# Kernel tuning notes

Measured on AMD Instinct MI355X. Metric: run time of the kernel, lower is better.

The kernel has to match this reference:

```python
"""Hybrid streaming-encoder trunk: DEPTH post-norm (DeepNorm) layers, each a single
mixer sub-layer made of three parallel head groups that read the same residual
stream through ONE combined input projection and write through ONE output
projection:
  A  gated linear attention (GLA, low-rank data-dependent decay, chunk-wise state)
  B  differential softmax attention (two maps, learned lambda, per-head RMSNorm)
  C  DSA-style sparse attention: lightweight relu indexer -> top-k key selection ->
     gathered latent (MLA / multi-query form) attention
Every branch output is multiplied by a SiLU gate path of its own width.
All mixing is chunk-causal with CHUNK = 64 (a frame sees its own chunk and all
earlier chunks). No positional encoding.
Inputs : x (BATCH, SEQ, D_MODEL) float32 plus per-layer parameters stacked on a
         leading DEPTH axis.
Output : (BATCH, SEQ, D_MODEL)
"""
import math
import jax, jax.numpy as jnp
from jax import lax

D_MODEL = 4096
BATCH = 1
SEQ = 16384
DEPTH = 4

CHUNK = 64
Q_BLOCK = 128
D_MIX = D_MODEL

GLA_HEADS = 4
GLA_DV = D_MIX // 2 // GLA_HEADS
GLA_DK = GLA_DV // 2
GLA_GATE_RANK = 16
GLA_TAU = 16.0

DIFF_HEADS = 4
DIFF_DV = D_MIX // 4 // DIFF_HEADS
DIFF_DQK = DIFF_DV // 2

SPA_HEADS = 8
SPA_DV = D_MIX // 4 // SPA_HEADS
SPA_LAT = 256
IDX_HEADS = 16
IDX_DIM = 64
IDX_TOPK_MAX = 256

LN_EPS = 1e-5
RMS_EPS = 1e-6

IN_WIDTHS = (
    GLA_HEADS * GLA_DK,
    GLA_HEADS * GLA_DK,
    GLA_HEADS * GLA_DV,
    GLA_GATE_RANK,
    GLA_HEADS * GLA_DV,
    DIFF_HEADS * 2 * DIFF_DQK,
    DIFF_HEADS * 2 * DIFF_DQK,
    DIFF_HEADS * DIFF_DV,
    DIFF_HEADS * DIFF_DV,
    SPA_HEADS * SPA_LAT,
    SPA_LAT,
    IDX_HEADS * IDX_DIM,
    IDX_DIM,
    IDX_HEADS,
    SPA_HEADS * SPA_DV,
)
N_IN = sum(IN_WIDTHS)


def _split_points():
    pts, acc = [], 0
    for w in IN_WIDTHS[:-1]:
        acc += w
        pts.append(acc)
    return pts


def _layernorm(x, g, b):
    xf = x.astype(jnp.float32)
    mu = jnp.mean(xf, axis=-1, keepdims=True)
    var = jnp.mean(jnp.square(xf - mu), axis=-1, keepdims=True)
    y = (xf - mu) * lax.rsqrt(var + LN_EPS) * g.astype(jnp.float32) + b.astype(jnp.float32)
    return y.astype(x.dtype)


def _rmsnorm(x, g):
    xf = x.astype(jnp.float32)
    y = xf * lax.rsqrt(jnp.mean(jnp.square(xf), axis=-1, keepdims=True) + RMS_EPS) * g.astype(jnp.float32)
    return y.astype(x.dtype)


def _to_blocks(t, nb):
    b = t.shape[0]
    return jnp.moveaxis(t.reshape(b, nb, Q_BLOCK, *t.shape[2:]), 1, 0)


def _gla(q, k, v, a_lr, w_gate2, b_gate, norm_g):
    """Chunk-causal GLA: every frame of chunk c reads the gated state after chunk c.
    S_t = diag(alpha_t) S_{t-1} + k_t v_t^T,  alpha_t = sigmoid(x W1 W2 + b)^(1/tau)."""
    f32 = jnp.float32
    bsz, s, _ = q.shape
    nc = s // CHUNK
    shp_k = (bsz, nc, CHUNK, GLA_HEADS, GLA_DK)
    q = q.astype(f32).reshape(shp_k) * (GLA_DK ** -0.5)
    k = k.astype(f32).reshape(shp_k)
    v = v.astype(f32).reshape(bsz, nc, CHUNK, GLA_HEADS, GLA_DV)
    z = (a_lr @ w_gate2 + b_gate).astype(f32)
    log_a = (jax.nn.log_sigmoid(z) / GLA_TAU).reshape(shp_k)
    cum = jnp.cumsum(log_a, axis=2)
    total = cum[:, :, -1]
    k_dec = k * jnp.exp(total[:, :, None] - cum)

    def step(state, inp):
        q_c, k_c, v_c, tot_c = inp
        state = jnp.exp(tot_c)[..., None] * state + jnp.einsum('bchk,bchv->bhkv', k_c, v_c)
        o_c = jnp.einsum('bchk,bhkv->bchv', q_c, state)
        return state, o_c

    xs = (jnp.moveaxis(q, 1, 0), jnp.moveaxis(k_dec, 1, 0), jnp.moveaxis(v, 1, 0), jnp.moveaxis(total, 1, 0))
    s0 = jnp.zeros((bsz, GLA_HEADS, GLA_DK, GLA_DV), f32)
    _, o = lax.scan(step, s0, xs)
    o = jnp.moveaxis(o, 0, 1).reshape(bsz, s, GLA_HEADS, GLA_DV)
    o = _rmsnorm(o, norm_g)
    return o.reshape(bsz, s, GLA_HEADS * GLA_DV)


def _diff_attn(q, k, v, lam_params, norm_g, lam_init):
    """Differential attention with block-causal chunk mask, 128-query blocks."""
    bsz, s, _ = q.shape
    nb = s // Q_BLOCK
    q = q.reshape(bsz, s, DIFF_HEADS, 2, DIFF_DQK)
    k = k.reshape(bsz, s, DIFF_HEADS, 2, DIFF_DQK)
    v = v.reshape(bsz, s, DIFF_HEADS, DIFF_DV)
    lp = lam_params.astype(jnp.float32)
    lam = jnp.exp(jnp.sum(lp[0] * lp[1])) - jnp.exp(jnp.sum(lp[2] * lp[3])) + lam_init
    k_chunk = jnp.arange(s) // CHUNK
    scale = DIFF_DQK ** -0.5

    def block(args):
        q_blk, i = args
        q_chunk = (i * Q_BLOCK + jnp.arange(Q_BLOCK)) // CHUNK
        mask = k_chunk[None, :] <= q_chunk[:, None]
        sc = jnp.einsum('bqhmd,bkhmd->bhmqk', q_blk, k).astype(jnp.float32) * scale
        p = jax.nn.softmax(jnp.where(mask, sc, -jnp.inf), axis=-1)
        a = p[:, :, 0] - lam * p[:, :, 1]
        return jnp.einsum('bhqk,bkhd->bqhd', a.astype(v.dtype), v)

    o = lax.map(block, (_to_blocks(q, nb), jnp.arange(nb)))
    o = jnp.moveaxis(o, 0, 1).reshape(bsz, s, DIFF_HEADS, DIFF_DV)
    o = _rmsnorm(o, norm_g) * (1.0 - lam_init)
    return o.reshape(bsz, s, DIFF_HEADS * DIFF_DV)


def _sparse_attn(q, c_kv, iq, ik, iw, kv_norm_g, ik_ln_g, ik_ln_b, w_uv):
    """Indexer I[t,s] = sum_h w[t,h] relu(q_idx[t,h].k_idx[s]); keep top-k chunk-admissible
    keys per query, gather their latent vectors, multi-query attention in latent space,
    per-head value up-projection."""
    bsz, s, _ = q.shape
    nb = s // Q_BLOCK
    topk = min(IDX_TOPK_MAX, s // 4)
    c = _rmsnorm(c_kv, kv_norm_g)
    ik = _layernorm(ik, ik_ln_g, ik_ln_b)
    q = q.reshape(bsz, s, SPA_HEADS, SPA_LAT)
    iq = iq.reshape(bsz, s, IDX_HEADS, IDX_DIM)
    iw = iw.astype(jnp.float32) * (IDX_HEADS ** -0.5)
    k_chunk = jnp.arange(s) // CHUNK

    def block(args):
        q_blk, iq_blk, iw_blk, i = args
        q_chunk = (i * Q_BLOCK + jnp.arange(Q_BLOCK)) // CHUNK
        admissible = k_chunk[None, :] <= q_chunk[:, None]
        rel = jax.nn.relu(jnp.einsum('bqhd,bsd->bqhs', iq_blk, ik).astype(jnp.float32)) * (IDX_DIM ** -0.5)
        score = jnp.einsum('bqhs,bqh->bqs', rel, iw_blk)
        score = jnp.where(admissible[None], score, -jnp.inf)
        _, idx = lax.top_k(score, topk)
        valid = k_chunk[idx] <= q_chunk[None, :, None]
        c_sel = jax.vmap(lambda cb, ib: cb[ib])(c, idx)
        sc = jnp.einsum('bqhd,bqkd->bqhk', q_blk, c_sel).astype(jnp.float32) * (SPA_LAT ** -0.5)
        p = jax.nn.softmax(jnp.where(valid[:, :, None, :], sc, -jnp.inf), axis=-1).astype(c.dtype)
        o_lat = jnp.einsum('bqhk,bqkd->bqhd', p, c_sel)
        return jnp.einsum('bqhd,hde->bqhe', o_lat, w_uv)

    o = lax.map(block, (_to_blocks(q, nb), _to_blocks(iq, nb), _to_blocks(iw, nb), jnp.arange(nb)))
    o = jnp.moveaxis(o, 0, 1)
    return o.reshape(bsz, s, SPA_HEADS * SPA_DV)


def setup_inputs(seed: int = 0) -> dict:
    key = jax.random.key(seed)
    ks = jax.random.split(key, 16)
    f32 = jnp.float32
    beta = (8.0 * DEPTH) ** -0.25
    nrm = lambda k, shp, sc: jax.random.normal(k, shp, f32) * sc
    return {
        "x": nrm(ks[0], (BATCH, SEQ, D_MODEL), 1.0),
        "w_in": nrm(ks[1], (DEPTH, D_MODEL, N_IN), D_MODEL ** -0.5),
        "w_out": nrm(ks[2], (DEPTH, D_MIX, D_MODEL), beta * D_MIX ** -0.5),
        "gla_w_gate2": nrm(ks[3], (DEPTH, GLA_GATE_RANK, GLA_HEADS * GLA_DK), GLA_GATE_RANK ** -0.5),
        "gla_b_gate": nrm(ks[4], (DEPTH, GLA_HEADS * GLA_DK), 0.1),
        "gla_norm_g": 1.0 + nrm(ks[5], (DEPTH, GLA_DV), 0.02),
        "diff_lambda": nrm(ks[6], (DEPTH, 4, DIFF_DQK), 0.1),
        "diff_norm_g": 1.0 + nrm(ks[7], (DEPTH, DIFF_DV), 0.02),
        "spa_kv_norm_g": 1.0 + nrm(ks[8], (DEPTH, SPA_LAT), 0.02),
        "spa_ik_ln_g": 1.0 + nrm(ks[9], (DEPTH, IDX_DIM), 0.02),
        "spa_ik_ln_b": nrm(ks[10], (DEPTH, IDX_DIM), 0.02),
        "spa_w_uv": nrm(ks[11], (DEPTH, SPA_HEADS, SPA_LAT, SPA_DV), SPA_LAT ** -0.5),
        "post_ln_g": 1.0 + nrm(ks[12], (DEPTH, D_MODEL), 0.02),
        "post_ln_b": nrm(ks[13], (DEPTH, D_MODEL), 0.02),
    }


def reference(x, w_in, w_out, gla_w_gate2, gla_b_gate, gla_norm_g, diff_lambda, diff_norm_g,
              spa_kv_norm_g, spa_ik_ln_g, spa_ik_ln_b, spa_w_uv, post_ln_g, post_ln_b):
    alpha = (2.0 * DEPTH) ** 0.25
    pts = _split_points()
    for l in range(DEPTH):
        h = x @ w_in[l]
        (aq, ak, av, aa, ag, bq, bk, bv, bg, cq, ckv, ciq, cik, ciw, cg) = jnp.split(h, pts, axis=-1)
        o_a = _gla(aq, ak, av, aa, gla_w_gate2[l], gla_b_gate[l], gla_norm_g[l])
        o_a = (o_a.astype(jnp.float32) * jax.nn.silu(ag.astype(jnp.float32))).astype(x.dtype)
        lam_init = 0.8 - 0.6 * math.exp(-0.3 * l)
        o_b = _diff_attn(bq, bk, bv, diff_lambda[l], diff_norm_g[l], lam_init)
        o_b = (o_b.astype(jnp.float32) * jax.nn.silu(bg.astype(jnp.float32))).astype(x.dtype)
        o_c = _sparse_attn(cq, ckv, ciq, cik, ciw, spa_kv_norm_g[l], spa_ik_ln_g[l], spa_ik_ln_b[l], spa_w_uv[l])
        o_c = (o_c.astype(jnp.float32) * jax.nn.silu(cg.astype(jnp.float32))).astype(x.dtype)
        y = jnp.concatenate([o_a, o_b, o_c], axis=-1) @ w_out[l]
        x = _layernorm(alpha * x + y, post_ln_g[l], post_ln_b[l])
    return x
```

## Files before the change

kernel.hip:

```cpp
#include <hip/hip_runtime.h>
#include <cstdio>
#include <cstdint>

#define GAS __attribute__((address_space(1)))
#define LAS __attribute__((address_space(3)))
typedef unsigned short bf16_t;
typedef short s16x4 __attribute__((ext_vector_type(4)));
typedef float f32x16 __attribute__((ext_vector_type(16)));
typedef unsigned u32x2 __attribute__((ext_vector_type(2)));
typedef GAS unsigned gu32;

__device__ __forceinline__ int hw_lane() { int r; asm volatile("v_mbcnt_lo_u32_b32 %0, -1, 0\n\tv_mbcnt_hi_u32_b32 %0, -1, %0" : "=v"(r)); return r; }

constexpr int SEQ = 16384, DM = 4096, DEPTH = 4, NIN = 14688, NPAD = 14848;
constexpr int CHUNK = 64, NCHUNK = SEQ / CHUNK;
constexpr int C_AQ = 0, C_AK = 1024, C_AV = 2048, C_AG = 4096, C_BQ = 6144, C_BK = 7168, C_BV = 8192, C_BG = 9216, C_CQ = 10240,
              C_CKV = 12288, C_CIQ = 12544, C_CG = 13568, C_CIK = 14592, C_AA = 14656, C_CIW = 14672;
__host__ __device__ __forceinline__ int srccol(int n) {
    if (n < 4096) return n;
    if (n < 6144) return n + 16;
    if (n < 13568) return n + 16;
    if (n < 14592) return n + 96;
    if (n < 14656) return n - 1008;
    if (n < 14672) return n - 10560;
// ... 658 lines not shown
              *(u32x4*)(B_O(F) + (size_t)t * DM + hd * 512 + 8 * lane) = o; }
      } }
    { const float* g = diff_g + (size_t)l * 256;
      const f32x4 g4 = *(const f32x4*)(g + 4 * lane); const float post = 1.f - lam_init;
      for (int u0 = gw; u0 < SEQ * 4; u0 += 2 * NGW) {
          f32x4 d[2]; u32x2 gr[2]; float ss[2];
#pragma unroll
          for (int k = 0; k < 2; ++k) { const int u = u0 + k * NGW, t = u >> 2, hd = u & 3;
              const float* src = B_OD(F) + (size_t)t * 2048 + hd * 512 + 4 * lane;
              const f32x4 a0 = *(const f32x4*)src, a1 = *(const f32x4*)(src + 256);
              gr[k] = *(const u32x2*)(B_H(F) + (size_t)t * NPAD + C_BG + hd * 256 + 4 * lane);
              d[k] = a0 - a1 * lam;
              ss[k] = (d[k][0] * d[k][0] + d[k][1] * d[k][1]) + (d[k][2] * d[k][2] + d[k][3] * d[k][3]); }
          wave_sum2(ss[0], ss[1]);
#pragma unroll
          for (int k = 0; k < 2; ++k) { const int u = u0 + k * NGW, t = u >> 2, hd = u & 3;
              const float rs = rsqrtf(ss[k] * (1.f / 256.f) + 1e-6f) * post;
              u32x2 o;
              o.x = cvtpk_c(d[k][0] * rs * g4[0] * silu(bflo(gr[k].x)), d[k][1] * rs * g4[1] * silu(bfhi(gr[k].x)));
              o.y = cvtpk_c(d[k][2] * rs * g4[2] * silu(bflo(gr[k].y)), d[k][3] * rs * g4[3] * silu(bfhi(gr[k].y)));
              *(u32x2*)(B_O(F) + (size_t)t * DM + 2048 + hd * 256 + 4 * lane) = o; }
      } }
}

__device__ __forceinline__ void ln_phase(Frame& F, int l, const float* ln_g, const float* ln_b, float* outp, bool dry) {
    int lane_ = hw_lane(); asm volatile("" : "+v"(lane_));
    const int gw = F.vcu * NWAVES + F.wave, NGW = F.G * NWAVES, lane = lane_;
    const float* g = ln_g + (size_t)l * DM; const float* b = ln_b + (size_t)l * DM;
    float* dst = dry ? B_OA(F) : ((l == DEPTH - 1) ? outp : B_XF(F));
    for (int t = gw; t < SEQ; t += NGW) {
        const f32x4* xr = (const f32x4*)(B_XF(F) + (size_t)t * DM) + lane;
        f32x4 v[16]; float s = 0.f;
#pragma unroll
        for (int j = 0; j < 16; ++j) { v[j] = xr[64 * j]; s += (v[j][0] + v[j][1]) + (v[j][2] + v[j][3]); }
        const float mean = wave_sum(s) * (1.f / DM); float s2 = 0.f;
#pragma unroll
        for (int j = 0; j < 16; ++j) { v[j] = v[j] - mean; s2 += (v[j][0] * v[j][0] + v[j][1] * v[j][1]) + (v[j][2] * v[j][2] + v[j][3] * v[j][3]); }
        const float rstd = rsqrtf(wave_sum(s2) * (1.f / DM) + 1e-5f);
        f32x4* orow = (f32x4*)(dst + (size_t)t * DM) + lane;
        u32x2* brow = (u32x2*)(B_XB(F) + (size_t)t * DM) + lane;
#pragma unroll
        for (int j = 0; j < 16; ++j) {
            const f32x4 gg = *((const f32x4*)g + lane + 64 * j), bb = *((const f32x4*)b + lane + 64 * j);
            const f32x4 y = v[j] * rstd * gg + bb;
            orow[64 * j] = y;
            u32x2 w; w.x = cvtpk_c(y[0], y[1]); w.y = cvtpk_c(y[2], y[3]); brow[64 * j] = w;
        }
    }
}
namespace gla {
constexpr int KD_ROW = 144, Q_ROW = 528, V_ROW = 144;
constexpr int L_KD = 0, L_Q = L_KD + 256 * KD_ROW, L_V = L_Q + 64 * Q_ROW, L_DEC = L_V + 128 * V_ROW, L_END = L_DEC + 1024;
}
static_assert(gla::L_END <= MISC_OFF, "GLA LDS map");
__device__ __forceinline__ void gla_unit(Frame& F, int unit) {
    using namespace gla;
    int tid_ = (F.wave * 64 + hw_lane()); asm volatile("" : "+v"(tid_));
    const int tid = tid_, lane = tid & 63, c16 = lane & 15, g = lane >> 4, wave = F.wave;
    const int head = unit >> 2, blk = unit & 3;
    const int dv0 = 128 * blk + 16 * wave;
    LAS unsigned char* lds = F.lds;
    f32x4 S[16];
#pragma unroll
    for (int T = 0; T < 16; ++T) S[T] = (f32x4){0.f, 0.f, 0.f, 0.f};
    const bf16_t* kd_g = B_KDT(F) + (size_t)head * 256 * 64 + (size_t)tid * 8;
    const bf16_t* q_g = B_H(F) + (size_t)(tid >> 5) * NPAD + C_AQ + head * 256 + (tid & 31) * 8;
    const bf16_t* v_g = B_VT(F) + ((size_t)head * 512 + 128 * blk) * 64 + (size_t)tid * 8;
    const float* d_g = B_DEC(F) + head * 256 + (tid & 63) * 4;
    const int kd_w = (tid >> 3) * KD_ROW + (tid & 7) * 16;
    const int q_w = (tid >> 5) * Q_ROW + (tid & 31) * 16;
    const int v_w = (tid >> 3) * V_ROW + (tid & 7) * 16;
    u32x4 skd[4], sq[4], sv[2]; f32x4 sd;
#define GLA_LOAD(c_) do { _Pragma("unroll") for (int i = 0; i < 4; ++i) skd[i] = *(const u32x4*)(kd_g + (size_t)(c_) * 1024 * 64 + i * 4096); \
        _Pragma("unroll") for (int i = 0; i < 4; ++i) sq[i] = *(const u32x4*)(q_g + (size_t)(64 * (c_) + 16 * i) * NPAD);                        \
        _Pragma("unroll") for (int i = 0; i < 2; ++i) sv[i] = *(const u32x4*)(v_g + (size_t)(c_) * 2048 * 64 + i * 4096);                        \
        if (tid < 64) sd = *(const f32x4*)(d_g + (size_t)(c_) * 1024); } while (0)
#define GLA_WRITE() do { _Pragma("unroll") for (int i = 0; i < 4; ++i) *(LAS u32x4*)(lds + L_KD + kd_w + i * 64 * KD_ROW) = skd[i];            \
        _Pragma("unroll") for (int i = 0; i < 4; ++i) *(LAS u32x4*)(lds + L_Q + q_w + i * 16 * Q_ROW) = sq[i];                                   \
        _Pragma("unroll") for (int i = 0; i < 2; ++i) *(LAS u32x4*)(lds + L_V + v_w + i * 64 * V_ROW) = sv[i];                                   \
        if (tid < 64) *(LAS f32x4*)(lds + L_DEC + tid * 16) = sd; } while (0)
    const int a_rd = L_KD + c16 * KD_ROW + 16 * g;
    const int b_rd = L_V + (16 * wave + c16) * V_ROW + 16 * g;
    const int q_rd = L_Q + c16 * Q_ROW + 8 * g;
    const int d_rd = L_DEC + 16 * g;
    float* o_l = B_OA(F) + (size_t)(4 * g) * 2048 + head * 512 + dv0 + c16;
    GLA_LOAD(0);
    __syncthreads();
    GLA_WRITE();
    for (int c = 0; c < NCHUNK; ++c) {
        __syncthreads();
        if (c + 1 < NCHUNK) GLA_LOAD(c + 1);
        const bf16x8 vb0 = *(const LAS bf16x8*)(lds + b_rd), vb1 = *(const LAS bf16x8*)(lds + b_rd + 64);
#pragma unroll
        for (int T4 = 0; T4 < 4; ++T4) {
            bf16x8 a[4][2]; f32x4 d4[4];
#pragma unroll
            for (int i = 0; i < 4; ++i) { const int T = 4 * T4 + i;
                a[i][0] = *(const LAS bf16x8*)(lds + a_rd + T * 16 * KD_ROW); a[i][1] = *(const LAS bf16x8*)(lds + a_rd + T * 16 * KD_ROW + 64);
                d4[i] = *(const LAS f32x4*)(lds + d_rd + 64 * T); }
#pragma unroll
            for (int i = 0; i < 4; ++i) { const int T = 4 * T4 + i;
                f32x4 acc = (f32x4){0.f, 0.f, 0.f, 0.f};
                acc = MFMA16(a[i][0], vb0, acc); acc = MFMA16(a[i][1], vb1, acc);
                S[T] = S[T] * d4[i] + acc; }
        }
        bf16x8 sb[8];
#pragma unroll
        for (int s = 0; s < 8; ++s) sb[s] = pack8f(S[2 * s][0], S[2 * s][1], S[2 * s][2], S[2 * s][3], S[2 * s + 1][0], S[2 * s + 1][1], S[2 * s + 1][2], S[2 * s + 1][3]);
#pragma unroll
        for (int tt = 0; tt < 4; ++tt) {
            u32x2 ql[8], qh[8];
#pragma unroll
            for (int s = 0; s < 8; ++s) { ql[s] = *(const LAS u32x2*)(lds + q_rd + tt * 16 * Q_ROW + 64 * s); qh[s] = *(const LAS u32x2*)(lds + q_rd + tt * 16 * Q_ROW + 64 * s + 32); }
            f32x4 acc = (f32x4){0.f, 0.f, 0.f, 0.f};
#pragma unroll
            for (int s = 0; s < 8; ++s) { const u32x4 aw = {ql[s].x, ql[s].y, qh[s].x, qh[s].y}; acc = MFMA16(__builtin_bit_cast(bf16x8, aw), sb[s], acc); }
            float* op = o_l + (size_t)(64 * c + 16 * tt) * 2048;
#pragma unroll
            for (int r = 0; r < 4; ++r) op[(size_t)r * 2048] = acc[r] * 0.0625f;
        }
        __syncthreads();
        if (c + 1 < NCHUNK) GLA_WRITE();
    }
#undef GLA_LOAD
#undef GLA_WRITE
}
__device__ __forceinline__ unsigned f2key(float s) { const unsigned b = __float_as_uint(s); return b ^ ((b >> 31) ? 0xFFFFFFFFu : 0x80000000u); }
__device__ __forceinline__ unsigned half_of(unsigned long long b, int hh) { return hh ? (unsigned)(b >> 32) : (unsigned)b; }
template <int EPL, int NB>
__device__ __forceinline__ void compactK(LAS unsigned* cv, int& cnt, unsigned& thr, int lane32, int hh) {
    unsigned k[EPL];
#pragma unroll
    for (int i = 0; i < EPL; ++i) { const int e = lane32 + 32 * i; const unsigned v = cv[e]; k[i] = (e < cnt) ? v : 0u; }
    unsigned T = 0u;
    for (int b = 31; b >= 32 - NB; --b) {
        const unsigned cand = T | (1u << b); int clo = 0, chi = 0;
#pragma unroll
        for (int i = 0; i < EPL; ++i) { const unsigned long long m = __ballot(k[i] >= cand); clo += __popc((unsigned)m); chi += __popc((unsigned)(m >> 32)); }
        if ((hh ? chi : clo) >= 256) T = cand;
        if (NB == 32 && clo == 256 && chi == 256) break;
    }
    const unsigned ltm = (1u << lane32) - 1u;
    int kept = 0;
#pragma unroll
    for (int i = 0; i < EPL; ++i) {
        const bool keep = (k[i] >= T) && (k[i] != 0u);
        const unsigned mk = half_of(__ballot(keep), hh);
        const int pos = kept + __popc(mk & ltm);
        if (keep) cv[pos] = k[i];
        kept += __popc(mk);
    }
    cnt = kept; thr = (NB == 32) ? T : (T ? T - 1u : 0u);
}
__device__ __forceinline__ int goff(int row, int ch) { return 512 * row + 16 * ((ch & 16) | ((ch & 15) ^ (((row & 3) << 2) | ((row >> 2) & 3)))); }

#ifndef SP_REPF
#define SP_REPF 1
#endif
#ifndef SP_REPB
#define SP_REPB 1
#endif
#ifndef SP_REPK
#define SP_REPK 1
#endif
#ifndef SP_REPX
#define SP_REPX 1
#endif
constexpr int SP_CAND = 0, SP_OL = 65536, SP_SEL = 131072, SP_END = SP_SEL + 8192;
static_assert(SP_END <= MISC_OFF, "sparse LDS map");
__device__ __forceinline__ void sparse_unit(Frame& F, int l, int unit) {
    int tid_ = (F.wave * 64 + hw_lane()); asm volatile("" : "+v"(tid_));
    const int tid = tid_, lane = tid & 63, wave = F.wave, r32 = lane & 31, hh = lane >> 5, c16 = lane & 15, g = lane >> 4;
    const int t0 = 16 * unit, tq0 = t0 + 2 * wave;
    const int N = 64 * ((t0 >> 6) + 1), nkb = N >> 5, ntile = (nkb + 7) >> 3;
    LAS unsigned char* reg = F.lds + SP_CAND + wave * 8192;
    LAS unsigned* cv = (LAS unsigned*)(reg + hh * 4096);
    LAS unsigned short* sel = (LAS unsigned short*)(F.lds + SP_SEL + wave * 1024);
    const bf16_t* H = B_H(F);
    int cnt = 0;
    {
        const int qq = (r32 >> 2) & 1, hd = (r32 & 3) + 4 * (r32 >> 3);
        bf16x8 A[4];
#pragma unroll
        for (int s = 0; s < 4; ++s) A[s] = *(const bf16x8*)(H + (size_t)(tq0 + qq) * NPAD + C_CIQ + hd * 64 + 16 * s + 8 * hh);
        float wv[16];
        { const bf16_t* wp = H + (size_t)(tq0 + hh) * NPAD + C_CIW;
          const bf16x8 w0 = *(const bf16x8*)wp, w1 = *(const bf16x8*)(wp + 8);
#pragma unroll
          for (int j = 0; j < 8; ++j) { wv[j] = bf2f((unsigned short)w0[j]) * 0.03125f; wv[8 + j] = bf2f((unsigned short)w1[j]) * 0.03125f; } }
        unsigned thr = 0u;
        const unsigned ltm = (1u << r32) - 1u;
        const bf16_t* kg = B_IKN(F) + (size_t)tid * 8;
        const int kw = SP_OL + (tid >> 3) * 128 + (((tid & 7) ^ ((tid >> 4) & 7)) * 16);
        int brd[4];
#pragma unroll
        for (int s = 0; s < 4; ++s) brd[s] = SP_OL + r32 * 128 + (((2 * s + hh) ^ ((r32 >> 1) & 7)) * 16);
        u32x4 stgA[4], stgB[4];
#define SP_KLOAD(st_, t_) do { _Pragma("unroll") for (int i = 0; i < 4; ++i) st_[i] = *(const u32x4*)(kg + (size_t)(t_) * 256 * 64 + i * 4096); } while (0)
#define SP_KWRITE(st_, b_) do { _Pragma("unroll") for (int i = 0; i < 4; ++i) *(LAS u32x4*)(F.lds + (b_) * 32768 + kw + i * 8192) = st_[i]; } while (0)
#define SP_TILE(tile_, b_) do {                                                                                                                  \
            { const bool full_ = __any(cnt > 640); if (lane == 0) F.MISC[16 + (b_) * 8 + wave] = full_ ? 1u : 0u; }                              \
            for (int rb_ = 0; rb_ < SP_REPB; ++rb_) __syncthreads();                                                                             \
            bool squeeze_ = __any(F.MISC[16 + (b_) * 8 + (lane & 7)] != 0u);                                                                     \
            const int nb_ = (nkb - 8 * (tile_)) < 8 ? (nkb - 8 * (tile_)) : 8;                                                                   \
            LAS unsigned char* tb_ = F.lds + (b_) * 32768;                                                                                       \
            for (int kb = 0; kb < nb_; kb += 2) {                                                                                                \
                if (squeeze_ || __any(cnt > 960)) { squeeze_ = false;                                                                            \
                    for (int rc_ = 0; rc_ < SP_REPK; ++rc_) compactK<32, 14>(cv, cnt, thr, r32, hh);                                             \
                    if (__any(cnt > 800)) compactK<32, 32>(cv, cnt, thr, r32, hh); }                                                             \
                float sc0 = 0.f, sc1 = 0.f;                                                                                                      \
                for (int rx_ = 0; rx_ < SP_REPX; ++rx_) {                                                                                        \
                bf16x8 B0[4], B1[4];                                                                                                             \
                _Pragma("unroll") for (int s = 0; s < 4; ++s) { B0[s] = *(const LAS bf16x8*)(tb_ + brd[s] + kb * 4096); B1[s] = *(const LAS bf16x8*)(tb_ + brd[s] + kb * 4096 + 4096); } \
                asm volatile("" : "+v"(B0[0]), "+v"(B0[1]), "+v"(B0[2]), "+v"(B0[3]), "+v"(B1[0]), "+v"(B1[1]), "+v"(B1[2]), "+v"(B1[3]));      \
                f32x16 acc0 = {}, acc1 = {};                                                                                                     \
                _Pragma("unroll") for (int s = 0; s < 4; ++s) { acc0 = MFMA32(A[s], B0[s], acc0); acc1 = MFMA32(A[s], B1[s], acc1); }            \
                { f32x2 s0_ = {0.f, 0.f}, s1_ = {0.f, 0.f};                                                                                      \
                _Pragma("unroll") for (int j = 0; j < 16; j += 2) { const int a0 = __float_as_int(acc0[j]), a1 = __float_as_int(acc0[j + 1]), b0 = __float_as_int(acc1[j]), b1 = __float_as_int(acc1[j + 1]); \
                    const f32x2 r0_ = {__int_as_float(a0 > 0 ? a0 : 0), __int_as_float(a1 > 0 ? a1 : 0)}, r1_ = {__int_as_float(b0 > 0 ? b0 : 0), __int_as_float(b1 > 0 ? b1 : 0)}; \
                    const f32x2 w_ = {wv[j], wv[j + 1]};                                                                                         \
                    s0_ = __builtin_elementwise_fma(r0_, w_, s0_); s1_ = __builtin_elementwise_fma(r1_, w_, s1_); }                               \
                sc0 = s0_[0] + s0_[1]; sc1 = s1_[0] + s1_[1]; }                                                                                  \
                asm volatile("" : "+v"(sc0), "+v"(sc1)); }                                                                                       \
                const unsigned ib_ = 16383u - (unsigned)(256 * (tile_) + 32 * kb + r32);                                                         \
                const unsigned key0 = (f2key(sc0) & 0xFFFFC000u) | ib_, key1 = (f2key(sc1) & 0xFFFFC000u) | (ib_ - 32u);                         \
                const bool f0 = key0 > thr, f1 = key1 > thr;                                                                                     \
                const unsigned m0 = half_of(__ballot(f0), hh), m1 = half_of(__ballot(f1), hh);                                                   \
                const int pos0 = cnt + __popc(m0 & ltm), pos1 = cnt + __popc(m0) + __popc(m1 & ltm);                                             \
                if (f0) cv[pos0] = key0;                                                                                                         \
                if (f1) cv[pos1] = key1;                                                                                                         \
                cnt += __popc(m0) + __popc(m1);                                                                                                  \
            } } while (0)
        SP_KLOAD(stgA, 0);
        SP_KWRITE(stgA, 0);
        __builtin_amdgcn_s_waitcnt(0x0F70);
        if (ntile > 1) SP_KLOAD(stgB, 1);
        for (int tile = 0; tile < ntile; tile += 2) {
            if (tile + 2 < ntile) SP_KLOAD(stgA, tile + 2);
            SP_TILE(tile, 0);
            if (tile + 1 >= ntile) break;
            SP_KWRITE(stgB, 1);
            if (tile + 3 < ntile) SP_KLOAD(stgB, tile + 3);
            SP_TILE(tile + 1, 1);
            if (tile + 2 < ntile) SP_KWRITE(stgA, 0);
        }
#undef SP_TILE
#undef SP_KLOAD
#undef SP_KWRITE
        if (__any(cnt > 256)) {
            compactK<32, 14>(cv, cnt, thr, r32, hh);
            if (__any(cnt > 512)) compactK<32, 32>(cv, cnt, thr, r32, hh); else compactK<16, 32>(cv, cnt, thr, r32, hh);
        }
#pragma unroll
        for (int i = 0; i < 8; ++i) { const int e = r32 + 32 * i; if (e < cnt) sel[hh * 256 + e] = (unsigned short)(16383u - (cv[e] & 0x3FFFu)); }
    }
    LDS_WAIT();
    __syncthreads();
    const int ns0 = __builtin_amdgcn_readlane(cnt, 0), ns1 = __builtin_amdgcn_readlane(cnt, 32);
    const int q4 = c16 >> 2, p4 = c16 & 3;
    const int trx = (q4 << 2) | g;
    const unsigned gb = (unsigned)(uintptr_t)reg;
    unsigned tra[8];
#pragma unroll
    for (int c = 0; c < 8; ++c) tra[c] = gb + 512 * (4 * g + q4) + 8 * (p4 & 1) + 16 * ((2 * c + (p4 >> 1)) ^ trx);
    LAS unsigned short* ol = (LAS unsigned short*)(F.lds + SP_OL + wave * 8192);
#pragma unroll 1
    for (int qi = 0; qi < 2; ++qi) {
        const int tq = tq0 + qi, ns = qi ? ns1 : ns0;
        bf16x8 qf[8];
#pragma unroll
        for (int s = 0; s < 8; ++s) { bf16x8 z = {}; qf[s] = (c16 < 8) ? *(const bf16x8*)(H + (size_t)tq * NPAD + C_CQ + c16 * 256 + 32 * s + 8 * g) : z; }
        f32x4 Z[16];
#pragma unroll
        for (int c = 0; c < 16; ++c) Z[c] = (f32x4){0.f, 0.f, 0.f, 0.f};
        float m = -1e30f, ls = 0.f;
        const int nsb = (ns + 15) >> 4;
        u32x4 datA[8], datB[8];
#define SP_GATHER(d_, j_) do { const int e_ = 16 * (j_) + c16; const int idx_ = (e_ < ns) ? (int)sel[qi * 256 + e_] : 0;                        \
            const bf16_t* rp_ = B_CN(F) + (size_t)idx_ * 256 + 8 * g;                                                                            \
            _Pragma("unroll") for (int i = 0; i < 8; ++i) d_[i] = *(const u32x4*)(rp_ + 32 * i); } while (0)
#define SP_GWRITE(d_) do { _Pragma("unroll") for (int i = 0; i < 8; ++i) *(LAS u32x4*)(reg + goff(c16, 4 * i + g)) = d_[i]; } while (0)
#define TRRD(dst, a, off) asm volatile("ds_read_b64_tr_b16 %0, %1 offset:%2" : "=&v"(dst) : "v"(a), "i"(off) : "memory")
#define SP_QK(d_) do { st = (f32x4){0.f, 0.f, 0.f, 0.f};                                                                                         \
            _Pragma("unroll") for (int s = 0; s < 8; ++s) st = MFMA16(__builtin_bit_cast(bf16x8, d_[s]), qf[s], st); } while (0)
#define SP_STEP(j_) do {                                                                                                                         \
            float mloc = -__builtin_inff();                                                                                                      \
            _Pragma("unroll") for (int r = 0; r < 4; ++r) { const int e = 16 * (j_) + 4 * g + r; const float v = (e < ns) ? st[r] * 0.0625f : -__builtin_inff(); st[r] = v; mloc = fmaxf(mloc, v); } \
            mloc = fmaxf(mloc, bperm_f(lane ^ 16, mloc)); mloc = fmaxf(mloc, bperm_f(lane ^ 32, mloc));                                                  \
            const float mn = fmaxf(m, mloc), alpha = __expf(m - mn);                                                                             \
            float ps = 0.f;                                                                                                                      \
            _Pragma("unroll") for (int r = 0; r < 4; ++r) { const float p = __expf(st[r] - mn); st[r] = p; ps += p; }                            \
            ps += bperm_f(lane ^ 16, ps); ps += bperm_f(lane ^ 32, ps);                                                                                  \
            ls = ls * alpha + ps; m = mn;                                                                                                        \
            const bf16x8 pa = pack8f(st[0], st[1], st[2], st[3], 0.f, 0.f, 0.f, 0.f);                                                            \
            if (__any(alpha < 1.f)) {                                                                                                            \
                float ar[4];                                                                                                                     \
                _Pragma("unroll") for (int r = 0; r < 4; ++r) ar[r] = bperm_f(4 * g + r, alpha);                                                  \
                _Pragma("unroll") for (int c = 0; c < 16; ++c) _Pragma("unroll") for (int r = 0; r < 4; ++r) Z[c][r] *= ar[r];                   \
            }                                                                                                                                    \
            _Pragma("unroll") for (int c = 0; c < 8; c += 2) {                                                                                   \
                s16x4 l0, l1, l2, l3;                                                                                                            \
                TRRD(l0, tra[c], 0); TRRD(l1, tra[c], 256); TRRD(l2, tra[c + 1], 0); TRRD(l3, tra[c + 1], 256);                                  \
                asm volatile("s_waitcnt lgkmcnt(0)" ::: "memory"); __builtin_amdgcn_sched_barrier(0);                                            \
                Z[c] = MFMA16(pa, ((bf16x8){l0[0], l0[1], l0[2], l0[3], 0, 0, 0, 0}), Z[c]);                                                     \
                Z[c + 8] = MFMA16(pa, ((bf16x8){l1[0], l1[1], l1[2], l1[3], 0, 0, 0, 0}), Z[c + 8]);                                             \
                Z[c + 1] = MFMA16(pa, ((bf16x8){l2[0], l2[1], l2[2], l2[3], 0, 0, 0, 0}), Z[c + 1]);                                             \
                Z[c + 9] = MFMA16(pa, ((bf16x8){l3[0], l3[1], l3[2], l3[3], 0, 0, 0, 0}), Z[c + 9]);                                             \
            } } while (0)
        f32x4 st;
        SP_GATHER(datA, 0);
        if (nsb > 1) SP_GATHER(datB, 1);
        for (int j = 0; j < nsb; j += 2) {
            SP_QK(datA); SP_GWRITE(datA);
            if (j + 2 < nsb) SP_GATHER(datA, j + 2);
            SP_STEP(j);
            if (j + 1 >= nsb) break;
            SP_QK(datB); SP_GWRITE(datB);
            if (j + 3 < nsb) SP_GATHER(datB, j + 3);
            SP_STEP(j + 1);
        }
#undef SP_QK
#undef SP_STEP
#undef TRRD
#undef SP_GATHER
#undef SP_GWRITE
        float inv[4];
#pragma unroll
        for (int r = 0; r < 4; ++r) inv[r] = 1.f / bperm_f(4 * g + r, ls);
        if (g < 2) {
#pragma unroll
            for (int c = 0; c < 16; ++c) {
                const int lat = 16 * c + c16;
#pragma unroll
                for (int r = 0; r < 4; ++r) ol[(qi * 8 + 4 * g + r) * 256 + lat] = (unsigned short)(cvtpk_c(Z[c][r] * inv[r], 0.f) & 0xffffu);
            }
        }
    }
    LDS_WAIT();
    __syncthreads();
    {
        const int hd = wave;
        bf16x8 A[8];
#pragma unroll
        for (int s = 0; s < 8; ++s) A[s] = *(const LAS bf16x8*)(F.lds + SP_OL + (c16 >> 1) * 8192 + (((c16 & 1) * 8 + hd) * 256 + 32 * s + 8 * g) * 2);
        const bf16_t* wb = B_WUVT(F) + ((size_t)(l * 8 + hd) * 128 + c16) * 256 + 8 * g;
#pragma unroll 1
        for (int n4 = 0; n4 < 2; ++n4) {
            bf16x8 b[4][8];
#pragma unroll
            for (int n = 0; n < 4; ++n)
#pragma unroll
                for (int s = 0; s < 8; ++s) b[n][s] = *(const bf16x8*)(wb + (size_t)(4 * n4 + n) * 16 * 256 + 32 * s);
#pragma unroll
            for (int n = 0; n < 4; ++n) {
                f32x4 acc = (f32x4){0.f, 0.f, 0.f, 0.f};
#pragma unroll
                for (int s = 0; s < 8; ++s) acc = MFMA16(A[s], b[n][s], acc);
#pragma unroll
                for (int r = 0; r < 4; ++r) { const int t = t0 + 4 * g + r; const int col = hd * 128 + 16 * (4 * n4 + n) + c16;
                    const float gt = bf2f(H[(size_t)t * NPAD + C_CG + col]);
                    B_O(F)[(size_t)t * DM + 3072 + col] = (bf16_t)(cvtpk_c(acc[r] * silu(gt), 0.f) & 0xffffu); }
            }
        }
    }
}
__device__ __forceinline__ dattn::BlockRef dattn_ref(const bf16_t* H, float* OD, int id) {
    dattn::BlockRef r; const int qb = 63 - (id >> 4), ph = id & 15, hd = ph >> 2, mp = (ph >> 1) & 1, e = ph & 1;
    r.Q = H + (size_t)(qb * 256) * NPAD + C_BQ + hd * 256 + mp * 128; r.K = H + C_BK + hd * 256 + mp * 128; r.V = H + C_BV + hd * 256 + e * 128;
    r.O = OD + (size_t)(qb * 256) * 2048 + hd * 512 + mp * 256 + e * 128; r.P0 = qb * 256; return r;
}
#ifndef REPBAR
#define REPBAR 1
#endif
#ifndef REPA
#define REPA 1
#endif
#ifndef REPB
#define REPB 1
#endif
#ifndef REPC
#define REPC 1
#endif
#ifndef REPG1
#define REPG1 1
#endif
#ifndef REPS
#define REPS 1
#endif
#ifndef MIXMASK
#define MIXMASK 7
#endif
__device__ __forceinline__ void mix_phase(Frame& F, int l) {
    if (MIXMASK & 1) for (int rep = 0; rep < REPA; ++rep) { const int qx = rep * 16 + l * 4 + 0;
        for (int u = grab(F, qx); u < 16; u = grab(F, qx)) gla_unit(F, u); }
    if (MIXMASK & 2) for (int rep = 0; rep < REPB; ++rep) { const int qx = rep * 16 + l * 4 + 1;
        int cur = grab(F, qx);
        if (cur < 1024) {
            dattn::Seam S;
            dattn::BlockRef rc = dattn_ref(B_H(F), B_OD(F), cur);
            dattn::prime(rc, (char*)F.lds, S, F.wave);
            for (;;) {
                const int nx = grab(F, qx); const bool last = nx >= 1024;
                const dattn::BlockRef rn = last ? rc : dattn_ref(B_H(F), B_OD(F), nx);
                dattn::block(rc, rn, (char*)F.lds, S, F.wave);
                if (last) break;
                rc = rn;
            }
            VM_WAIT(); __syncthreads();
        }
    }
    if (MIXMASK & 4) for (int rep = 0; rep < REPC; ++rep) { const int qx = rep * 16 + l * 4 + 2;
        for (int u = grab(F, qx); u < SEQ / 16; u = grab(F, qx)) sparse_unit(F, l, SEQ / 16 - 1 - u); }
}

struct Args { const float* in[14]; float* out; unsigned char* ws; int ph_lo, ph_hi, li, pad; };
constexpr int NPHASE = 1 + 6 * DEPTH;
__global__ void __launch_bounds__(NWAVES * 64, 2) trunk_fwd(Args args) {
    extern __shared__ __attribute__((aligned(16))) unsigned char lds[];
    Frame F;
    F.lds = (LAS unsigned char*)lds;
    F.MISC = (volatile LAS unsigned*)(F.lds + MISC_OFF);
    F.wave = __builtin_amdgcn_readfirstlane((int)threadIdx.x >> 6);
    F.G = gridDim.x; { const int bx = blockIdx.x; F.vcu = (F.G % 8 == 0) ? (bx % 8) * (F.G / 8) + bx / 8 : bx; }
    F.ws = args.ws;
    F.ctl = (gu32*)(args.ws + WS_CTL);
    if (threadIdx.x < 128) ((LAS unsigned*)(F.lds + MISC_OFF))[threadIdx.x] = 0u;
    __syncthreads();
    XcdBarrier bar = xcd_barrier_post((unsigned*)(F.ctl + CW_BAR), F.MISC + 0);
#ifndef PMASK
#define PMASK 0x7f
#endif
#define IN(k) true
#define SEAM(k) do { if ((k) + 1 < NPHASE) { XcdBarrier b2_ = bar; unsigned xx_ = b2_.x; asm volatile("" : "+s"(xx_)); b2_.x = xx_; for (int rb_ = 0; rb_ < REPBAR; ++rb_) xcd_barrier(b2_); } } while (0)
    if ((PMASK & 1) && IN(0)) { p0_prologue(F, args.in[0], args.in[1], args.in[2], args.in[11]); SEAM(0); }
    for (int l = 0; l < DEPTH; ++l) {
        const int pb = 1 + 6 * l;
        const float lam_init = 0.8f - 0.6f * expf(-0.3f * (float)l);
        if ((PMASK & 2) && IN(pb + 0)) {
            pg8::Gemm g{B_XB(F), B_WTIN(F) + (size_t)l * NPAD * DM, SEQ, NPAD, DM}; pg8::StaticOrder S; S.init(SEQ, NPAD, F.G, (int)blockIdx.x);
            pg8::EpiBf16Plain E{B_H(F), NPAD};
            for (int rep = 0; rep < REPG1; ++rep) pg8::gemm_phase<pg8::EpiBf16Plain, pg8::StaticOrder, true, true>(F.lds, g, S, E, F.wave);
            SEAM(pb + 0);
        }
        if ((PMASK & 4) && IN(pb + 1)) { for (int rep = 0; rep < REPS; ++rep) prep_phase(F, l, args.in[3], args.in[4], args.in[8], args.in[9], args.in[10]); SEAM(pb + 1); }
        if ((PMASK & 8) && IN(pb + 2)) { mix_phase(F, l); SEAM(pb + 2); }
        if ((PMASK & 16) && IN(pb + 3)) { for (int rep = 0; rep < REPS; ++rep) post_phase(F, l, lam_init, args.in[5], args.in[6], args.in[7]); SEAM(pb + 3); }
        if ((PMASK & 32) && IN(pb + 4)) {
            pg8::Gemm g{B_O(F), B_WTOUT(F) + (size_t)l * DM * DM, SEQ, DM, DM}; pg8::StaticOrder S; S.init(SEQ, DM, F.G, (int)blockIdx.x);
            pg8::EpiResid E{l == 0 ? args.in[0] : B_XF(F), B_XF(F), DM, 1.6817928305074290f};
            pg8::gemm_phase<pg8::EpiResid, pg8::StaticOrder, true, true>(F.lds, g, S, E, F.wave);
            SEAM(pb + 4);
        }
        if ((PMASK & 64) && IN(pb + 5)) {
#if defined(REPLN)
            ln_phase(F, l, args.in[12], args.in[13], args.out, true);
#endif
            ln_phase(F, l, args.in[12], args.in[13], args.out, false); SEAM(pb + 5); }
    }
#undef IN
#undef SEAM
}

#ifndef MK_N_LAUNCHES
#define MK_N_LAUNCHES 1
#endif
extern "C" void kernel_launch(void* const* d_in, const int* in_sizes, int n_in, void* d_out, int out_size, void* d_ws, size_t ws_size, hipStream_t stream) {
    static int grid = 0;
    if (grid == 0) {
        if (n_in != 14 || in_sizes[0] != SEQ * DM || out_size != SEQ * DM || ws_size < WS_END) {
            fprintf(stderr, "kernel_launch: shape mismatch (n_in %d, in0 %d, out %d, ws %zu; need ws >= %zu)\n", n_in, n_in > 0 ? in_sizes[0] : -1, out_size, ws_size, (size_t)WS_END); grid = -1; return; }
        int dev = 0, cus = 0, per_cu = 0;
        if (hipGetDevice(&dev) != hipSuccess || hipDeviceGetAttribute(&cus, hipDeviceAttributeMultiprocessorCount, dev) != hipSuccess) { grid = -1; return; }
        if (hipFuncSetAttribute((const void*)trunk_fwd, hipFuncAttributeMaxDynamicSharedMemorySize, LDS_BYTES) != hipSuccess) { fprintf(stderr, "kernel_launch: hipFuncSetAttribute failed\n"); grid = -1; return; }
        if (hipOccupancyMaxActiveBlocksPerMultiprocessor(&per_cu, (const void*)trunk_fwd, NWAVES * 64, LDS_BYTES) != hipSuccess || per_cu < 1)
            fprintf(stderr, "kernel_launch: occupancy query reports %d workgroups per CU\n", per_cu);
        (void)hipGetLastError();
        grid = cus;
    }
    if (grid < 0) return;
    if (hipMemsetAsync((char*)d_ws + WS_CTL, 0, CTL_ZERO_BYTES, stream) != hipSuccess) return;
    Args a{};
    for (int i = 0; i < 14; ++i) a.in[i] = (const float*)d_in[i];
    a.out = (float*)d_out; a.ws = (unsigned char*)d_ws;
    a.ph_lo = 0; a.ph_hi = NPHASE; a.li = 0; a.pad = 0;
    hipLaunchKernelGGL(trunk_fwd, dim3(grid), dim3(NWAVES * 64), LDS_BYTES, stream, a);
    const hipError_t le = hipPeekAtLastError();
    if (le != hipSuccess) fprintf(stderr, "kernel_launch: launch failed: %s\n", hipGetErrorName(le));
}
```

Before: 19.34 ms.

## Replace differential-attention block path with triple-buffered DMA-to-LDS flash kernel

Adds a new differential-attention block routine that uses 128-query blocks and 64-key tiles. K and V tiles are loaded directly into LDS through global_load_lds with three K slots and three V buffers, and the QK product for the next tile is overlapped with softmax and PV for the current one. PV operands are read with transposed LDS reads. The swizzle used for the sparse gather LDS layout changes to match the new V layout. The new path is on by default and replaces the primed seam-based dattn pipeline; the finer work units and different tiling add scheduling risk.

Measured after the change: 18.77 ms. -3.0%, faster.

```diff
diff --git a/kernel.hip b/kernel.hip
--- a/kernel.hip
+++ b/kernel.hip
@@ -834,7 +834,7 @@
     }
     cnt = kept; thr = (NB == 32) ? T : (T ? T - 1u : 0u);
 }
-__device__ __forceinline__ int goff(int row, int ch) { return 512 * row + 16 * ((ch & 16) | ((ch & 15) ^ (((row & 3) << 2) | ((row >> 2) & 3)))); }
+__device__ __forceinline__ int goff(int row, int ch) { return 512 * row + 16 * ((ch & 16) | ((ch & 15) ^ (((row & 3) << 2) | (((row >> 2) & 1) << 1)))); }
 
 #ifndef SP_REPF
 #define SP_REPF 1
@@ -940,7 +940,7 @@
     __syncthreads();
     const int ns0 = __builtin_amdgcn_readlane(cnt, 0), ns1 = __builtin_amdgcn_readlane(cnt, 32);
     const int q4 = c16 >> 2, p4 = c16 & 3;
-    const int trx = (q4 << 2) | g;
+    const int trx = (q4 << 2) | ((g & 1) << 1);
     const unsigned gb = (unsigned)(uintptr_t)reg;
     unsigned tra[8];
 #pragma unroll
@@ -1046,6 +1046,129 @@
         }
     }
 }
+namespace da2 {
+constexpr int VB = 32768, KB0 = 98304, KBS = 16384;
+constexpr float C2 = 0.08838834764831845f * 1.4426950408889634f;
+static_assert(KB0 + 3 * KBS <= MISC_OFF, "da2 LDS map");
+__device__ __forceinline__ void block(Frame& F, int id) {
+    int tid_ = F.wave * 64 + hw_lane(); asm volatile("" : "+v"(tid_));
+    const int tid = tid_, lane = tid & 63, c16 = lane & 15, g = lane >> 4, wave = F.wave;
+    const int qb = 127 - (id >> 3), hm = id & 7, hd = hm >> 1, mp = hm & 1;
+    const int P0 = 128 * qb, NT = 2 * qb + 2;
+    const int cw = (P0 + 16 * wave) >> 6;
+    const bf16_t* H = B_H(F);
+    LAS unsigned char* lds = F.lds;
+    bf16x8 qf[4];
+#pragma unroll
+    for (int s = 0; s < 4; ++s) qf[s] = *(const bf16x8*)(H + (size_t)(P0 + 16 * wave + c16) * NPAD + C_BQ + hd * 256 + mp * 128 + 32 * s + 8 * g);
+    const bf16_t* Kb = H + C_BK + hd * 256 + mp * 128;
+    const bf16_t* Vb = H + C_BV + hd * 256;
+    int kofs[2], vofs[4];
+#pragma unroll
+    for (int i = 0; i < 2; ++i) { const int row = 8 * wave + 4 * i + (lane >> 4); kofs[i] = row * NPAD + 8 * ((lane & 15) ^ (row & 15)); }
+#pragma unroll
+    for (int i = 0; i < 4; ++i) { const int row = 8 * wave + 2 * i + (lane >> 5), sl = lane & 31; vofs[i] = row * NPAD + 8 * ((sl & 16) | ((sl & 15) ^ (((row & 3) << 2) | (((row >> 2) & 1) << 1)))); }
+    int ksw[4];
+#pragma unroll
+    for (int s = 0; s < 4; ++s) ksw[s] = KB0 + c16 * 256 + (((4 * s + g) ^ c16) * 16);
+    const int q4 = c16 >> 2, p4 = c16 & 3, trx = (q4 << 2) | ((g & 1) << 1);
+    const unsigned lb = (unsigned)(uintptr_t)lds;
+    unsigned tra[8];
+#pragma unroll
+    for (int c = 0; c < 8; ++c) { tra[c] = lb + 512 * (4 * g + q4) + 8 * (p4 & 1) + 16 * ((2 * c + (p4 >> 1)) ^ trx); }
+    f32x4 O[16];
+#pragma unroll
+    for (int c = 0; c < 16; ++c) O[c] = (f32x4){0.f, 0.f, 0.f, 0.f};
+    float m = -1e30f, l = 0.f;
+    f32x4 st[4], sn[4];
+#define DA_DMAK(t_, slot_) do { const int tt_ = (t_) < NT ? (t_) : NT - 1; _Pragma("unroll") for (int i = 0; i < 2; ++i)                                \
+        __builtin_amdgcn_global_load_lds((const unsigned*)(Kb + (size_t)(64 * tt_) * NPAD + kofs[i]), (LAS unsigned*)(lds + KB0 + (slot_) * KBS + (2 * wave + i) * 1024), 16, 0, 0); } while (0)
+#define DA_DMAV(t_, buf_) do { const int tt_ = (t_) < NT ? (t_) : NT - 1; _Pragma("unroll") for (int i = 0; i < 4; ++i)                                 \
+        __builtin_amdgcn_global_load_lds((const unsigned*)(Vb + (size_t)(64 * tt_) * NPAD + vofs[i]), (LAS unsigned*)(lds + (buf_) * VB + (4 * wave + i) * 1024), 16, 0, 0); } while (0)
+#define DA_TR(dst, a, off) asm volatile("ds_read_b64_tr_b16 %0, %1 offset:%2" : "=&v"(dst) : "v"(a), "i"(off) : "memory")
+#define DA_TR8(A_, c_, o_, L0, H0, L1, H1, L2, H2, L3, H3) do { const unsigned ta_ = tra[c_] + (A_);                                             \
+        DA_TR(L0, ta_, (o_) + 0); DA_TR(H0, ta_, (o_) + 8192); DA_TR(L1, ta_, (o_) + 256); DA_TR(H1, ta_, (o_) + 8448);                           \
+        DA_TR(L2, ta_, (o_) + 16384); DA_TR(H2, ta_, (o_) + 24576); DA_TR(L3, ta_, (o_) + 16640); DA_TR(H3, ta_, (o_) + 24832); } while (0)
+#define DA_MM4(c_, L0, H0, L1, H1, L2, H2, L3, H3) do {                                                                                          \
+        O[c_] = MFMA16(pa0, ((bf16x8){L0[0], L0[1], L0[2], L0[3], H0[0], H0[1], H0[2], H0[3]}), O[c_]);                                          \
+        O[c_ + 8] = MFMA16(pa0, ((bf16x8){L1[0], L1[1], L1[2], L1[3], H1[0], H1[1], H1[2], H1[3]}), O[c_ + 8]);                                  \
+        O[c_] = MFMA16(pa1, ((bf16x8){L2[0], L2[1], L2[2], L2[3], H2[0], H2[1], H2[2], H2[3]}), O[c_]);                                          \
+        O[c_ + 8] = MFMA16(pa1, ((bf16x8){L3[0], L3[1], L3[2], L3[3], H3[0], H3[1], H3[2], H3[3]}), O[c_ + 8]); } while (0)
+#define DA_WAITL(n_) do { asm volatile("s_waitcnt lgkmcnt(" #n_ ")" ::: "memory"); __builtin_amdgcn_sched_barrier(0); } while (0)
+#define DA_QK(dst_, koff_) do {                                                                                                                  \
+        _Pragma("unroll") for (int T = 0; T < 4; ++T) { bf16x8 a_[4];                                                                            \
+            _Pragma("unroll") for (int s = 0; s < 4; ++s) a_[s] = *(const LAS bf16x8*)(lds + (koff_) + ksw[s] + T * 4096);                       \
+            asm volatile("" : "+v"(a_[0]), "+v"(a_[1]), "+v"(a_[2]), "+v"(a_[3]));                                                               \
+            dst_[T] = (f32x4){0.f, 0.f, 0.f, 0.f};                                                                                               \
+            _Pragma("unroll") for (int s = 0; s < 4; ++s) dst_[T] = MFMA16(a_[s], qf[s], dst_[T]); } } while (0)
+#define DA_SM() \
+        float mloc = st[0][0];                                                                                                                   \
+        _Pragma("unroll") for (int T = 0; T < 4; ++T) _Pragma("unroll") for (int r = 0; r < 4; ++r) mloc = fmaxf(mloc, st[T][r]);                \
+        mloc = fmaxf(mloc, bperm_f(lane ^ 16, mloc)); mloc = fmaxf(mloc, bperm_f(lane ^ 32, mloc));                                              \
+        const float mn = fmaxf(m, mloc), alpha = __builtin_amdgcn_exp2f((m - mn) * C2), mnL = -mn * C2;                                         \
+        float ps = 0.f;                                                                                                                          \
+        _Pragma("unroll") for (int T = 0; T < 4; ++T) _Pragma("unroll") for (int r = 0; r < 4; ++r) { const float p = __builtin_amdgcn_exp2f(fmaf(st[T][r], C2, mnL)); st[T][r] = p; ps += p; } \
+        ps += bperm_f(lane ^ 16, ps); ps += bperm_f(lane ^ 32, ps);                                                                              \
+        l = l * alpha + ps; m = mn;                                                                                                              \
+        const bf16x8 pa0 = pack8f(st[0][0], st[0][1], st[0][2], st[0][3], st[1][0], st[1][1], st[1][2], st[1][3]);                               \
+        const bf16x8 pa1 = pack8f(st[2][0], st[2][1], st[2][2], st[2][3], st[3][0], st[3][1], st[3][2], st[3][3]);
+#define DA_RESC() do { if (__any(alpha < 1.f)) { float ar[4];                                                                                    \
+            _Pragma("unroll") for (int r = 0; r < 4; ++r) ar[r] = bperm_f(4 * g + r, alpha);                                                     \
+            _Pragma("unroll") for (int c = 0; c < 16; ++c) _Pragma("unroll") for (int r = 0; r < 4; ++r) O[c][r] *= ar[r]; } } while (0)
+#define DA_PV(A_, o_) do { s16x4 xl0, xh0, xl1, xh1, xl2, xh2, xl3, xh3, yl0, yh0, yl1, yh1, yl2, yh2, yl3, yh3;                                 \
+          LDS_WAIT();                                                                                                                            \
+          DA_TR8(A_, 0, o_, xl0, xh0, xl1, xh1, xl2, xh2, xl3, xh3);                                                                             \
+          DA_TR8(A_, 1, o_, yl0, yh0, yl1, yh1, yl2, yh2, yl3, yh3); DA_WAITL(8); DA_MM4(0, xl0, xh0, xl1, xh1, xl2, xh2, xl3, xh3);             \
+          DA_TR8(A_, 2, o_, xl0, xh0, xl1, xh1, xl2, xh2, xl3, xh3); DA_WAITL(8); DA_MM4(1, yl0, yh0, yl1, yh1, yl2, yh2, yl3, yh3);             \
+          DA_TR8(A_, 3, o_, yl0, yh0, yl1, yh1, yl2, yh2, yl3, yh3); DA_WAITL(8); DA_MM4(2, xl0, xh0, xl1, xh1, xl2, xh2, xl3, xh3);             \
+          DA_TR8(A_, 4, o_, xl0, xh0, xl1, xh1, xl2, xh2, xl3, xh3); DA_WAITL(8); DA_MM4(3, yl0, yh0, yl1, yh1, yl2, yh2, yl3, yh3);             \
+          DA_TR8(A_, 5, o_, yl0, yh0, yl1, yh1, yl2, yh2, yl3, yh3); DA_WAITL(8); DA_MM4(4, xl0, xh0, xl1, xh1, xl2, xh2, xl3, xh3);             \
+          DA_TR8(A_, 6, o_, xl0, xh0, xl1, xh1, xl2, xh2, xl3, xh3); DA_WAITL(8); DA_MM4(5, yl0, yh0, yl1, yh1, yl2, yh2, yl3, yh3);             \
+          DA_TR8(A_, 7, o_, yl0, yh0, yl1, yh1, yl2, yh2, yl3, yh3); DA_WAITL(8); DA_MM4(6, xl0, xh0, xl1, xh1, xl2, xh2, xl3, xh3);             \
+          DA_WAITL(0); DA_MM4(7, yl0, yh0, yl1, yh1, yl2, yh2, yl3, yh3); } while (0)
+#define DA_ITER(t_, p_, A_, o_) do {                                                                                                             \
+        asm volatile("s_waitcnt vmcnt(6)" ::: "memory"); __builtin_amdgcn_s_barrier(); asm volatile("" ::: "memory");                            \
+        DA_DMAK((t_) + 3, (p_)); DA_DMAV((t_) + 2, ((p_) + 2) % 3);                                                                              \
+        const bool nxt_ = ((t_) + 1 < NT) && ((t_) + 1 <= cw);                                                                                   \
+          \
+        if (nxt_) DA_QK(sn, (((p_) + 1) % 3) * KBS);                                                                                             \
+        if ((t_) <= cw) { DA_SM() DA_RESC(); DA_PV(A_, o_); }                                                                                    \
+        if (nxt_) { _Pragma("unroll") for (int T = 0; T < 4; ++T) st[T] = sn[T]; } } while (0)
+    asm volatile("s_waitcnt vmcnt(0)" ::: "memory");
+    __syncthreads();
+    DA_DMAK(0, 0); DA_DMAV(0, 0); DA_DMAK(1, 1);
+    DA_DMAK(2, 2); DA_DMAV(1, 1);
+    asm volatile("s_waitcnt vmcnt(6)" ::: "memory"); __builtin_amdgcn_s_barrier(); asm volatile("" ::: "memory");
+    DA_QK(st, 0);
+    for (int t = 0; t < NT; t += 3) {
+        DA_ITER(t, 0, 0u, 0);
+        if (t + 1 >= NT) break;
+        DA_ITER(t + 1, 1, 0u, 32768);
+        if (t + 2 >= NT) break;
+        DA_ITER(t + 2, 2, 65536u, 0);
+    }
+    asm volatile("s_waitcnt vmcnt(0)" ::: "memory");
+#undef DA_ITER
+#undef DA_PV
+#undef DA_RESC
+#undef DA_SM
+#undef DA_QK
+#undef DA_TR8
+#undef DA_MM4
+#undef DA_WAITL
+#undef DA_TR
+#undef DA_DMAK
+#undef DA_DMAV
+    float inv[4];
+#pragma unroll
+    for (int r = 0; r < 4; ++r) inv[r] = 1.f / bperm_f(4 * g + r, l);
+    float* Op = B_OD(F) + (size_t)(P0 + 16 * wave + 4 * g) * 2048 + hd * 512 + mp * 256 + c16;
+#pragma unroll
+    for (int c = 0; c < 16; ++c)
+#pragma unroll
+        for (int r = 0; r < 4; ++r) Op[(size_t)r * 2048 + 16 * c] = O[c][r] * inv[r];
+}
+}
 __device__ __forceinline__ dattn::BlockRef dattn_ref(const bf16_t* H, float* OD, int id) {
     dattn::BlockRef r; const int qb = 63 - (id >> 4), ph = id & 15, hd = ph >> 2, mp = (ph >> 1) & 1, e = ph & 1;
     r.Q = H + (size_t)(qb * 256) * NPAD + C_BQ + hd * 256 + mp * 128; r.K = H + C_BK + hd * 256 + mp * 128; r.V = H + C_BV + hd * 256 + e * 128;
@@ -1075,6 +1198,15 @@
 __device__ __forceinline__ void mix_phase(Frame& F, int l) {
     if (MIXMASK & 1) for (int rep = 0; rep < REPA; ++rep) { const int qx = rep * 16 + l * 4 + 0;
         for (int u = grab(F, qx); u < 16; u = grab(F, qx)) gla_unit(F, u); }
+#ifndef USE_DA2
+#define USE_DA2 1
+#endif
+#if USE_DA2
+    if (MIXMASK & 2) for (int rep = 0; rep < REPB; ++rep) { const int qx = rep * 16 + l * 4 + 1;
+        for (int u = grab(F, qx); u < 1024; u = grab(F, qx)) da2::block(F, u);
+        __syncthreads();
+    }
+#else
     if (MIXMASK & 2) for (int rep = 0; rep < REPB; ++rep) { const int qx = rep * 16 + l * 4 + 1;
         int cur = grab(F, qx);
         if (cur < 1024) {
@@ -1091,6 +1223,7 @@
             VM_WAIT(); __syncthreads();
         }
     }
+#endif
     if (MIXMASK & 4) for (int rep = 0; rep < REPC; ++rep) { const int qx = rep * 16 + l * 4 + 2;
         for (int u = grab(F, qx); u < SEQ / 16; u = grab(F, qx)) sparse_unit(F, l, SEQ / 16 - 1 - u); }
 }
```
